# Performance work log

Measured on AMD Instinct MI355X. Metric: run time of the kernel, lower is better.

## Reference

```python
import jax, jax.numpy as jnp
from jax import lax
import numpy as np

D_MODEL = 2048
BATCH = 2
SEQ = 16384
DEPTH = 2

GRID_W = 64
CTX_LEN = 256
RET_HEADS = 8
RET_QK_DIM = D_MODEL // RET_HEADS
RET_V_DIM = D_MODEL // RET_HEADS
RET_WIDTH = RET_HEADS * RET_QK_DIM
RET_CHUNK = 128
ROPE_HALF = RET_QK_DIM // 2
ROPE_FREQS = ROPE_HALF // 2
ROPE_BASE = 10000.0
LRU_WIDTH = D_MODEL
LRU_BLOCKS = 8
LRU_BLOCK_DIM = LRU_WIDTH // LRU_BLOCKS
LRU_C = 8.0
CONV_W = 4
CONV_PAD = (2, 1)
FFN_HIDDEN = ((8 * D_MODEL // 3 + 255) // 256) * 256
NORM_EPS = 1e-6
IN_SIZES = (RET_WIDTH,) * 4 + (LRU_WIDTH,) * 2 + (D_MODEL,) * 2
IN_COLS = sum(IN_SIZES)


def _normal(key, shape, scale):
    return jax.random.normal(key, shape, jnp.float32) * scale


def rms_norm(x, g):
    xf = x.astype(jnp.float32)
    y = xf * lax.rsqrt(jnp.mean(xf * xf, axis=-1, keepdims=True) + NORM_EPS)
    return (y * g.astype(jnp.float32)).astype(x.dtype)


def head_norm(o, g):
    b, h, n, dv = o.shape
    of = o.astype(jnp.float32)
    mu = jnp.mean(of, axis=-1, keepdims=True)
    var = jnp.mean(jnp.square(of - mu), axis=-1, keepdims=True)
    y = (of - mu) * lax.rsqrt(var + NORM_EPS)
    y = y.transpose(0, 2, 1, 3).reshape(b, n, h * dv) * g.astype(jnp.float32)
    return y.astype(o.dtype)


def to_heads(t):
    b, n, _ = t.shape
    return t.reshape(b, n, RET_HEADS, -1).transpose(0, 2, 1, 3)


def rope_tables(row, col):
    inv = ROPE_BASE ** (-jnp.arange(ROPE_FREQS, dtype=jnp.float32) / ROPE_FREQS)
    ang_r = row[:, None] * inv[None, :]
    ang_c = col[:, None] * inv[None, :]
    return (jnp.cos(ang_r), jnp.sin(ang_r), jnp.cos(ang_c), jnp.sin(ang_c))


def apply_rope_2d(t, cos_r, sin_r, cos_c, sin_c):
    def rot(p, cs, sn):
        cs = cs.astype(p.dtype)
        sn = sn.astype(p.dtype)
        p1, p2 = p[..., :ROPE_FREQS], p[..., ROPE_FREQS:]
        return jnp.concatenate([p1 * cs - p2 * sn, p1 * sn + p2 * cs], axis=-1)
    return jnp.concatenate([rot(t[..., :ROPE_HALF], cos_r, sin_r),
                            rot(t[..., ROPE_HALF:], cos_c, sin_c)], axis=-1)


def retention_scan(q, k, v, log_g, s0):
    b, h, n, _ = q.shape
    dv = v.shape[-1]
    nc = n // RET_CHUNK

    def chunks(t):
        return t.reshape(b, h, nc, RET_CHUNK, t.shape[-1]).transpose(2, 0, 1, 3, 4)

    idx = jnp.arange(RET_CHUNK, dtype=jnp.float32)
    diff = idx[:, None] - idx[None, :]
    lg = log_g.astype(jnp.float32)
    causal = diff >= 0
    decay_in = jnp.where(causal[None], jnp.exp(jnp.where(causal, diff, 0.0)[None] * lg[:, None, None]), 0.0).astype(q.dtype)
    decay_q = jnp.exp((idx + 1.0)[None, :] * lg[:, None]).astype(q.dtype)
    decay_k = jnp.exp((RET_CHUNK - 1.0 - idx)[None, :] * lg[:, None]).astype(q.dtype)
    decay_s = jnp.exp(RET_CHUNK * lg).astype(q.dtype)

    def step(s, qkv):
        qc, kc, vc = qkv
        att = jnp.einsum('bhid,bhjd->bhij', qc, kc) * decay_in
        o = (jnp.einsum('bhij,bhje->bhie', att, vc)
             + jnp.einsum('bhid,bhde->bhie', qc, s) * decay_q[None, :, :, None])
        s = s * decay_s[None, :, None, None] + jnp.einsum('bhjd,bhje->bhde', kc * decay_k[None, :, :, None], vc)
        return s, o

    s_fin, o = lax.scan(step, s0, (chunks(q), chunks(k), chunks(v)))
    o = o.transpose(1, 2, 0, 3, 4).reshape(b, h, n, dv)
    return o, s_fin


def bidir_retention(q, k, v, log_g, s0_f, s0_b):
    o_f, s_f = retention_scan(q, k, v, log_g[0], s0_f)
    fl = lambda t: jnp.flip(t, axis=2)
    o_b, s_b = retention_scan(fl(q), fl(k), fl(v), log_g[1], s0_b)
    return o_f + fl(o_b), s_f, s_b


def dwconv(x, w, bias):
    y = lax.conv_general_dilated(x, w[:, None, :].astype(x.dtype), window_strides=(1,), padding=[CONV_PAD],
                                 dimension_numbers=('NWC', 'WIO', 'NWC'), feature_group_count=x.shape[-1])
    return y + bias.astype(x.dtype)


def rglru_scan(x, w_a, b_a, w_x, b_x, lam, h0):
    xf = x.astype(jnp.float32)
    b, n, w = xf.shape
    xb = xf.reshape(b, n, LRU_BLOCKS, LRU_BLOCK_DIM)
    r = jax.nn.sigmoid(jnp.einsum('bnki,kij->bnkj', xb, w_a.astype(jnp.float32)).reshape(b, n, w) + b_a.astype(jnp.float32))
    i = jax.nn.sigmoid(jnp.einsum('bnki,kij->bnkj', xb, w_x.astype(jnp.float32)).reshape(b, n, w) + b_x.astype(jnp.float32))
    log_a = -LRU_C * r * jax.nn.softplus(-lam.astype(jnp.float32))
    a = jnp.exp(log_a)
    u = jnp.sqrt(-jnp.expm1(2.0 * log_a)) * (i * xf)
    u = u.at[:, 0].add(a[:, 0] * h0)

    def comb(lhs, rhs):
        a1, b1 = lhs
        a2, b2 = rhs
        return a1 * a2, a2 * b1 + b2

    _, h = lax.associative_scan(comb, (a, u), axis=1)
    return h, h[:, -1]


def bidir_rglru(x, w_a, b_a, w_x, b_x, lam, h0_f, h0_b):
    h_f, hf_fin = rglru_scan(x, w_a[0], b_a[0], w_x[0], b_x[0], lam[0], h0_f)
    h_b, hb_fin = rglru_scan(jnp.flip(x, axis=1), w_a[1], b_a[1], w_x[1], b_x[1], lam[1], h0_b)
    return h_f + jnp.flip(h_b, axis=1), hf_fin, hb_fin


def token_mixer(h_lat, h_ctx, rope, w_in, b_in, ret_decay, ret_gn, conv_w, conv_b,
                lru_wa, lru_ba, lru_wx, lru_bx, lru_lambda, w_ret_o, w_lru_o, w_out, with_ctx):
    splits = [int(s) for s in np.cumsum(IN_SIZES)[:-1]]
    pl = jnp.split(h_lat @ w_in + b_in, splits, axis=-1)
    pc = jnp.split(h_ctx @ w_in + b_in, splits, axis=-1)
    b = h_lat.shape[0]

    log_g = jax.nn.log_sigmoid(ret_decay.astype(jnp.float32))
    k_scale = RET_QK_DIM ** -0.5
    qc, kc, vc = to_heads(pc[0]), to_heads(pc[1]) * k_scale, to_heads(pc[2])
    ql = apply_rope_2d(to_heads(pl[0]), *rope)
    kl = apply_rope_2d(to_heads(pl[1]), *rope) * k_scale
    vl = to_heads(pl[2])
    s0 = jnp.zeros((b, RET_HEADS, RET_QK_DIM, RET_V_DIM), qc.dtype)
    o_c, s_f, s_b = bidir_retention(qc, kc, vc, log_g, s0, s0)
    o_l, _, _ = bidir_retention(ql, kl, vl, log_g, s_f, s_b)

    xc = dwconv(pc[4], conv_w, conv_b)
    xl = dwconv(pl[4], conv_w, conv_b)
    h0 = jnp.zeros((b, LRU_WIDTH), jnp.float32)
    r_c, hf, hb = bidir_rglru(xc, lru_wa, lru_ba, lru_wx, lru_bx, lru_lambda, h0, h0)
    r_l, _, _ = bidir_rglru(xl, lru_wa, lru_ba, lru_wx, lru_bx, lru_lambda, hf, hb)

    def merge(o, p, r):
        y_r = jax.nn.silu(p[3]) * head_norm(o, ret_gn)
        y_l = r.astype(p[5].dtype) * jax.nn.gelu(p[5])
        y = jax.nn.sigmoid(p[6]) * (y_r @ w_ret_o) + jax.nn.sigmoid(p[7]) * (y_l @ w_lru_o)
        return y @ w_out

    y_lat = merge(o_l, pl, r_l)
    y_ctx = merge(o_c, pc, r_c) if with_ctx else None
    return y_lat, y_ctx


def swiglu(h, w_ffn_in, w_ffn_out):
    a, g = jnp.split(h @ w_ffn_in, 2, axis=-1)
    return (jax.nn.silu(a) * g) @ w_ffn_out


def setup_inputs(seed: int = 0) -> dict:
    key = jax.random.key(seed)
    ks = jax.random.split(key, 26)
    f32 = jnp.float32
    base = 1.0 - 2.0 ** (-5.0 - jnp.arange(RET_HEADS, dtype=f32))
    ret_decay = (jnp.broadcast_to(jnp.log(base) - jnp.log1p(-base), (DEPTH, 2, RET_HEADS))
                 + _normal(ks[12], (DEPTH, 2, RET_HEADS), 0.01))
    u = jax.random.uniform(ks[20], (DEPTH, 2, LRU_WIDTH), f32, 0.9, 0.999)
    s = u ** (1.0 / LRU_C)
    lru_lambda = jnp.log(s) - jnp.log1p(-s)
    return {
        'x': _normal(ks[0], (BATCH, SEQ, D_MODEL), 1.0),
        'c': _normal(ks[1], (BATCH, D_MODEL), 1.0),
        'ctx': _normal(ks[2], (BATCH, CTX_LEN, D_MODEL), 1.0),
        'c_ctx': _normal(ks[3], (D_MODEL,), 1.0),
        'w_mod': _normal(ks[4], (DEPTH, D_MODEL, 6 * D_MODEL), 0.5 * D_MODEL ** -0.5),
        'b_mod': _normal(ks[5], (DEPTH, 6 * D_MODEL), 0.02),
        'g_pre_mix': 1.0 + _normal(ks[6], (DEPTH, D_MODEL), 0.02),
        'g_post_mix': 1.0 + _normal(ks[7], (DEPTH, D_MODEL), 0.02),
        'g_pre_ffn': 1.0 + _normal(ks[8], (DEPTH, D_MODEL), 0.02),
        'g_post_ffn': 1.0 + _normal(ks[9], (DEPTH, D_MODEL), 0.02),
        'w_in': _normal(ks[10], (DEPTH, D_MODEL, IN_COLS), D_MODEL ** -0.5),
        'b_in': _normal(ks[11], (DEPTH, IN_COLS), 0.02),
        'ret_decay': ret_decay,
        'ret_gn': 1.0 + _normal(ks[13], (DEPTH, RET_WIDTH), 0.02),
        'conv_w': _normal(ks[14], (DEPTH, CONV_W, LRU_WIDTH), CONV_W ** -0.5),
        'conv_b': _normal(ks[15], (DEPTH, LRU_WIDTH), 0.02),
        'lru_wa': _normal(ks[16], (DEPTH, 2, LRU_BLOCKS, LRU_BLOCK_DIM, LRU_BLOCK_DIM), LRU_BLOCK_DIM ** -0.5),
        'lru_ba': _normal(ks[17], (DEPTH, 2, LRU_WIDTH), 0.02),
        'lru_wx': _normal(ks[18], (DEPTH, 2, LRU_BLOCKS, LRU_BLOCK_DIM, LRU_BLOCK_DIM), LRU_BLOCK_DIM ** -0.5),
        'lru_bx': _normal(ks[19], (DEPTH, 2, LRU_WIDTH), 0.02),
        'lru_lambda': lru_lambda,
        'w_ret_o': _normal(ks[21], (DEPTH, RET_WIDTH, D_MODEL), RET_WIDTH ** -0.5),
        'w_lru_o': _normal(ks[22], (DEPTH, LRU_WIDTH, D_MODEL), LRU_WIDTH ** -0.5),
        'w_out': _normal(ks[23], (DEPTH, D_MODEL, D_MODEL), D_MODEL ** -0.5),
        'w_ffn_in': _normal(ks[24], (DEPTH, D_MODEL, 2 * FFN_HIDDEN), D_MODEL ** -0.5),
        'w_ffn_out': _normal(ks[25], (DEPTH, FFN_HIDDEN, D_MODEL), FFN_HIDDEN ** -0.5),
    }


def reference(x, c, ctx, c_ctx, w_mod, b_mod, g_pre_mix, g_post_mix, g_pre_ffn, g_post_ffn,
              w_in, b_in, ret_decay, ret_gn, conv_w, conv_b, lru_wa, lru_ba, lru_wx, lru_bx,
              lru_lambda, w_ret_o, w_lru_o, w_out, w_ffn_in, w_ffn_out):
    n = x.shape[1]
    rows = n // GRID_W
    row = jnp.repeat(jnp.arange(rows, dtype=jnp.float32), GRID_W)
    col = jnp.tile(jnp.arange(GRID_W, dtype=jnp.float32), rows)
    rope = rope_tables(row, col)
    for l in range(DEPTH):
        with_ctx = l < DEPTH - 1
        m_lat = (jax.nn.silu(c) @ w_mod[l] + b_mod[l])[:, None, :]
        m_ctx = jax.nn.silu(c_ctx) @ w_mod[l] + b_mod[l]
        sh1, sc1, ga1, sh2, sc2, ga2 = jnp.split(m_lat, 6, axis=-1)
        csh1, csc1, cga1, csh2, csc2, cga2 = jnp.split(m_ctx, 6, axis=-1)

        h_lat = rms_norm(x, g_pre_mix[l]) * (1.0 + sc1) + sh1
        h_ctx = rms_norm(ctx, g_pre_mix[l]) * (1.0 + csc1) + csh1
        y_lat, y_ctx = token_mixer(h_lat, h_ctx, rope, w_in[l], b_in[l], ret_decay[l], ret_gn[l],
                                   conv_w[l], conv_b[l], lru_wa[l], lru_ba[l], lru_wx[l], lru_bx[l],
                                   lru_lambda[l], w_ret_o[l], w_lru_o[l], w_out[l], with_ctx)
        x = x + ga1 * rms_norm(y_lat, g_post_mix[l])
        f_lat = swiglu(rms_norm(x, g_pre_ffn[l]) * (1.0 + sc2) + sh2, w_ffn_in[l], w_ffn_out[l])
        x = x + ga2 * rms_norm(f_lat, g_post_ffn[l])

        if with_ctx:
# ... rest of the reference not shown
```

## Files before the change

kernel.hip:

```cpp
#include <hip/hip_runtime.h>
#include <cstdio>
#include <cstdint>

#ifndef MK_PER_PHASE
#define MK_PER_PHASE 0
#endif

#define LAS __attribute__((address_space(3)))
#define GAS __attribute__((address_space(1)))
typedef unsigned short bf16_t;
typedef short bf16x8 __attribute__((ext_vector_type(8)));
typedef float f32x4 __attribute__((ext_vector_type(4)));
typedef float f32x2 __attribute__((ext_vector_type(2)));
typedef unsigned u32x4 __attribute__((ext_vector_type(4)));
typedef unsigned u32x2 __attribute__((ext_vector_type(2)));

constexpr int DM = 2048, NBATCH = 2, SEQ = 16384, CTXL = 256, DEPTH = 2, NH = 8, HD = 256, FFH = 5632, INC = 16384;
constexpr int MLAT = NBATCH * SEQ, MCTX = NBATCH * CTXL;
constexpr int LCH = 128;
constexpr float EPS = 1e-6f;
constexpr size_t MiB = 1u << 20;
constexpr size_t WS_CTL = 0, CTL_ZERO_BYTES = 1 * MiB;
constexpr size_t WS_MOD = 1 * MiB;
constexpr size_t WS_ROPE = 2 * MiB;
// ... 358 lines not shown
                    const f32x4 cf0 = *(const f32x4*)cfp, cf1 = *(const f32x4*)(cfp + 4), cb0 = *(const f32x4*)cbp, cb1 = *(const f32x4*)(cbp + 4);
#pragma unroll
                    for (int mp = 0; mp < 2; ++mp) {
                    u32x4 hfw[2], afw[2], hbw[2], abw[2];
#pragma unroll
                    for (int mm = 0; mm < 2; ++mm) { const size_t off = (size_t)(row0 + ai * 128 + 2 * mp + mm) * DM + col0 + bj * 128;
                        hfw[mm] = *(const u32x4*)(HLf + off); afw[mm] = *(const u32x4*)(ACf + off); hbw[mm] = *(const u32x4*)(HLb + off); abw[mm] = *(const u32x4*)(ACb + off); }
#pragma unroll
                    for (int mm = 0; mm < 2; ++mm) { const int m = 2 * mp + mm;
                        const size_t off = (size_t)(row0 + ai * 128 + m) * DM + col0 + bj * 128;
                        const u32x4 hf = hfw[mm], af = afw[mm], hb = hbw[mm], ab = abw[mm];
                        f32x4 v0 = acc[ai][bj][m][0] + bv[bj][0], v1 = acc[ai][bj][m][1] + bv[bj][1];
#pragma unroll
                        for (int j = 0; j < 4; ++j) { v0[j] = fgelu(v0[j]); v1[j] = fgelu(v1[j]); }
                        const f32x4 r0 = (f32x4){bf_lo(hf.x) + bf_lo(hb.x), bf_hi(hf.x) + bf_hi(hb.x), bf_lo(hf.y) + bf_lo(hb.y), bf_hi(hf.y) + bf_hi(hb.y)}
                                       + (f32x4){bf_lo(af.x), bf_hi(af.x), bf_lo(af.y), bf_hi(af.y)} * cf0 + (f32x4){bf_lo(ab.x), bf_hi(ab.x), bf_lo(ab.y), bf_hi(ab.y)} * cb0;
                        const f32x4 r1 = (f32x4){bf_lo(hf.z) + bf_lo(hb.z), bf_hi(hf.z) + bf_hi(hb.z), bf_lo(hf.w) + bf_lo(hb.w), bf_hi(hf.w) + bf_hi(hb.w)}
                                       + (f32x4){bf_lo(af.z), bf_hi(af.z), bf_lo(af.w), bf_hi(af.w)} * cf1 + (f32x4){bf_lo(ab.z), bf_hi(ab.z), bf_lo(ab.w), bf_hi(ab.w)} * cb1;
                        v0 = v0 * r0; v1 = v1 * r1;
                        u32x4 w; w.x = cvt_pk_bf16(v0[0], v0[1]); w.y = cvt_pk_bf16(v0[2], v0[3]); w.z = cvt_pk_bf16(v1[0], v1[1]); w.w = cvt_pk_bf16(v1[2], v1[3]);
                        ST16(HLf + off, w);
                    }
                    }
                }
            }
        } else {
            const int slot = g == 4 ? 5 : g + 2;
            bf16_t* base = (bf16_t*)(slots + (size_t)slot * SLOT);
#pragma unroll
            for (int ai = 0; ai < 2; ++ai)
#pragma unroll
                for (int m = 0; m < 4; ++m) {
                    bf16_t* rowp = base + (size_t)(row0 + ai * 128 + m) * DM + col0;
#pragma unroll
                    for (int bj = 0; bj < 2; ++bj) {
                        f32x4 v0 = acc[ai][bj][m][0] + bv[bj][0], v1 = acc[ai][bj][m][1] + bv[bj][1];
                        if (g >= 6) {
#pragma unroll
                            for (int j = 0; j < 4; ++j) { v0[j] = fsigmoid(v0[j]); v1[j] = fsigmoid(v1[j]); }
                        }
                        u32x4 w; w.x = cvt_pk_bf16(v0[0], v0[1]); w.y = cvt_pk_bf16(v0[2], v0[3]); w.z = cvt_pk_bf16(v1[0], v1[1]); w.w = cvt_pk_bf16(v1[2], v1[3]);
                        ST16(rowp + bj * 128, w);
                    }
                }
        }
        return false;
    }
};

struct SchedGate { pg8::TileOrder T; const char* XL; const char* WG;
    __device__ __forceinline__ bool next(int i, UD& u) const { int pm, pn, seg; if (!T.tile(i, pm, pn, seg)) return false; u.pm = pm; u.pn = pn; u.seg = 0;
        const int k = (pn >> 1) & 7; u.A = XL + (size_t)pm * 256 * 4096 + k * 512; u.B = WG + (size_t)pn * 256 * 512; u.lda = 4096u; u.ldb = 512u; return true; } };
template <int CTRL> __device__ __forceinline__ float dpp_f(float idv, float v) { return __int_as_float(__builtin_amdgcn_update_dpp(__float_as_int(idv), __float_as_int(v), CTRL, 0xF, 0xF, false)); }
template <bool BWD> __device__ __forceinline__ void row_scan(float& P, float& H, float& Pe, float& He) {
#define RS_STEP(d) { const float Pn = dpp_f<(BWD ? 0x100 : 0x110) | (d)>(1.0f, P), Hn = dpp_f<(BWD ? 0x100 : 0x110) | (d)>(0.0f, H); H = P * Hn + H; P = P * Pn; }
    RS_STEP(1) RS_STEP(2) RS_STEP(4) RS_STEP(8)
#undef RS_STEP
    Pe = dpp_f<(BWD ? 0x100 : 0x110) | 1>(1.0f, P); He = dpp_f<(BWD ? 0x100 : 0x110) | 1>(0.0f, H);
}
struct EpiGate {
    static constexpr bool PERMA = true;
    const bf16_t* XL; bf16_t* HL0; bf16_t* HL1; bf16_t* AC0; bf16_t* AC1; float* PT; float* HT; const float* ba; const float* bx; const float* cl;
    template <bool BWD> __device__ __forceinline__ void run(f32x4 (&acc)[2][2][4][2], const UD& u, int wr, int wc, int fr, int fq) const {
        const int dir = BWD ? 1 : 0, k = (u.pn >> 1) & 7, half = u.pn & 1;
        const int ch0 = 256 * k + 128 * half + 32 * wc + 8 * fq, row0 = u.pm * 256 + wr * 64 + 4 * fr;
        bf16_t* hl = BWD ? HL1 : HL0; bf16_t* ac = BWD ? AC1 : AC0;
#pragma unroll
        for (int ai = 0; ai < 2; ++ai) {
            u32x4 xw[4];
#pragma unroll
            for (int m = 0; m < 4; ++m) xw[m] = *(const u32x4*)(XL + (size_t)(row0 + ai * 128 + m) * DM + ch0);
            unsigned pkh[2][4][2], pka[2][4][2];
#pragma unroll
            for (int n = 0; n < 2; ++n) {
                const f32x4 bav = *(const f32x4*)(ba + dir * DM + ch0 + 4 * n), bxv = *(const f32x4*)(bx + dir * DM + ch0 + 4 * n), clv = *(const f32x4*)(cl + dir * DM + ch0 + 4 * n);
                f32x4 pt, ht;
#pragma unroll
                for (int jp = 0; jp < 2; ++jp) {
                    float av[4][2], uv[4][2];
#pragma unroll
                    for (int m = 0; m < 4; ++m) {
                        const unsigned xx = n ? (jp ? xw[m].w : xw[m].z) : (jp ? xw[m].y : xw[m].x);
#pragma unroll
                        for (int jj = 0; jj < 2; ++jj) { const int j = 2 * jp + jj;
                            const float r = fsigmoid(acc[ai][0][m][n][j] + bav[j]), ig = fsigmoid(acc[ai][1][m][n][j] + bxv[j]);
                            const float a = __builtin_amdgcn_exp2f(r * clv[j] * 1.44269504089f);
                            av[m][jj] = a; uv[m][jj] = __builtin_amdgcn_sqrtf(fmaxf(1.0f - a * a, 0.f)) * ig * (jj ? bf_hi(xx) : bf_lo(xx)); }
                    }
#pragma unroll
                    for (int jj = 0; jj < 2; ++jj) {
                        float P = 1.0f, H = 0.0f;
#pragma unroll
                        for (int q = 0; q < 4; ++q) { const int m = BWD ? 3 - q : q; H = av[m][jj] * H + uv[m][jj]; P = P * av[m][jj]; uv[m][jj] = H; av[m][jj] = P; }
                        float Pe, He; row_scan<BWD>(P, H, Pe, He);
                        pt[2 * jp + jj] = P; ht[2 * jp + jj] = H;
#pragma unroll
                        for (int m = 0; m < 4; ++m) { uv[m][jj] = uv[m][jj] + av[m][jj] * He; av[m][jj] = av[m][jj] * Pe; }
                    }
#pragma unroll
                    for (int m = 0; m < 4; ++m) { pkh[n][m][jp] = cvt_pk_bf16(uv[m][0], uv[m][1]); pka[n][m][jp] = cvt_pk_bf16(av[m][0], av[m][1]); }
                }
                if (fr == (BWD ? 0 : 15)) { const size_t o = ((size_t)(dir * 256 + u.pm * 4 + ai * 2 + wr)) * DM + ch0 + 4 * n; *(f32x4*)(PT + o) = pt; *(f32x4*)(HT + o) = ht; }
            }
#pragma unroll
            for (int m = 0; m < 4; ++m) {
                const size_t off = (size_t)(row0 + ai * 128 + m) * DM + ch0;
                u32x4 w1, w2; w1.x = pkh[0][m][0]; w1.y = pkh[0][m][1]; w1.z = pkh[1][m][0]; w1.w = pkh[1][m][1]; w2.x = pka[0][m][0]; w2.y = pka[0][m][1]; w2.z = pka[1][m][0]; w2.w = pka[1][m][1];
                *(u32x4*)(hl + off) = w1; *(u32x4*)(ac + off) = w2;
            }
        }
    }
    __device__ __forceinline__ bool operator()(f32x4 (&acc)[2][2][4][2], const UD& u, int wr, int wc, int fr, int fq) const {
        if ((u.pn >> 4) == 0) run<false>(acc, u, wr, wc, fr, fq); else run<true>(acc, u, wr, wc, fr, fq);
        return false;
    }
};

struct SchedAtt { pg8::TileOrder T; const char* Q; const char* K;
    __device__ __forceinline__ bool next(int i, UD& u) const { int pm, pn, seg; if (!T.tile(i, pm, pn, seg)) return false; u.pm = pm; u.pn = pn; u.seg = 0;
        u.A = Q + (size_t)pm * 256 * 4096 + pn * 512; u.B = K + (size_t)pm * 256 * 4096 + pn * 512; u.lda = 4096u; u.ldb = 4096u; return true; } };
struct EpiAtt {
    static constexpr bool PERMA = false;
    bf16_t* P; const float* lg2;
    __device__ __forceinline__ bool operator()(f32x4 (&acc)[2][2][4][2], const UD& u, int wr, int wc, int fr, int fq) const {
        const float l2f = lg2[u.pn], l2b = lg2[8 + u.pn];
        bf16_t* base = P + (size_t)(u.pm * 8 + u.pn) * 65536;
#pragma unroll
        for (int ai = 0; ai < 2; ++ai)
#pragma unroll
            for (int m = 0; m < 4; ++m) {
                const int i = ai * 128 + wr * 64 + m * 16 + fr;
#pragma unroll
                for (int bj = 0; bj < 2; ++bj) {
                    const int j0 = bj * 128 + wc * 32 + 8 * fq;
                    float o[8];
#pragma unroll
                    for (int n = 0; n < 2; ++n)
#pragma unroll
                        for (int j = 0; j < 4; ++j) { const int d = i - (j0 + 4 * n + j);
// ... 90 lines not shown
                for (int bj = 0; bj < 2; ++bj) {
                    const size_t off = (size_t)(row0 + ai * 128 + m * 16) * DM + col0 + bj * 128;
                    const u32x4 g7w = *(const u32x4*)(G7 + off);
                    const float g7[8] = {bf_lo(g7w.x), bf_hi(g7w.x), bf_lo(g7w.y), bf_hi(g7w.y), bf_lo(g7w.z), bf_hi(g7w.z), bf_lo(g7w.w), bf_hi(g7w.w)};
                    if (u.seg == 0) {
                        const u32x4 g6w = *(const u32x4*)(G6 + off);
                        const float g6[8] = {bf_lo(g6w.x), bf_hi(g6w.x), bf_lo(g6w.y), bf_hi(g6w.y), bf_lo(g6w.z), bf_hi(g6w.z), bf_lo(g6w.w), bf_hi(g6w.w)};
#pragma unroll
                        for (int n = 0; n < 2; ++n)
#pragma unroll
                            for (int j = 0; j < 4; ++j) acc[ai][bj][m][n][j] *= g6[4 * n + j] * __builtin_amdgcn_rcpf(fmaxf(g7[4 * n + j], 1e-30f));
                    } else {
                        float o[8];
#pragma unroll
                        for (int n = 0; n < 2; ++n)
#pragma unroll
                            for (int j = 0; j < 4; ++j) o[4 * n + j] = acc[ai][bj][m][n][j] * g7[4 * n + j];
                        u32x4 w; w.x = cvt_pk_bf16(o[0], o[1]); w.y = cvt_pk_bf16(o[2], o[3]); w.z = cvt_pk_bf16(o[4], o[5]); w.w = cvt_pk_bf16(o[6], o[7]);
                        ST16(YM + off, w);
                    }
                }
        return u.seg == 0;
    }
};

struct SchedPlain { pg8::TileOrder T; const char* A; const char* B; unsigned lda, ldb;
    __device__ __forceinline__ bool next(int i, UD& u) const { int pm, pn, seg; if (!T.tile(i, pm, pn, seg)) return false; u.pm = pm; u.pn = pn; u.seg = 0;
        u.A = A + (size_t)pm * 256 * lda; u.B = B + (size_t)pn * 256 * ldb; u.lda = lda; u.ldb = ldb; return true; } };
struct EpiPlain {
    static constexpr bool PERMA = false;
    bf16_t* C; int ldc;
    __device__ __forceinline__ bool operator()(f32x4 (&acc)[2][2][4][2], const UD& u, int wr, int wc, int fr, int fq) const {
        const int row0 = u.pm * 256 + wr * 64 + fr, col0 = u.pn * 256 + wc * 32 + 8 * fq;
#pragma unroll
        for (int ai = 0; ai < 2; ++ai)
#pragma unroll
            for (int m = 0; m < 4; ++m)
#pragma unroll
                for (int bj = 0; bj < 2; ++bj) { const f32x4 v0 = acc[ai][bj][m][0], v1 = acc[ai][bj][m][1];
                    u32x4 w; w.x = cvt_pk_bf16(v0[0], v0[1]); w.y = cvt_pk_bf16(v0[2], v0[3]); w.z = cvt_pk_bf16(v1[0], v1[1]); w.w = cvt_pk_bf16(v1[2], v1[3]);
                    ST16(C + (size_t)(row0 + ai * 128 + m * 16) * ldc + col0 + bj * 128, w); }
        return false;
    }
};
struct EpiFfn1 {
    static constexpr bool PERMA = false;
    bf16_t* Fo;
    __device__ __forceinline__ bool operator()(f32x4 (&acc)[2][2][4][2], const UD& u, int wr, int wc, int fr, int fq) const {
        const int row0 = u.pm * 256 + wr * 64 + fr, col0 = u.pn * 128 + wc * 32 + 8 * fq;
#pragma unroll
        for (int ai = 0; ai < 2; ++ai)
#pragma unroll
            for (int m = 0; m < 4; ++m) {
                float o[8];
#pragma unroll
                for (int n = 0; n < 2; ++n)
#pragma unroll
                    for (int j = 0; j < 4; ++j) o[4 * n + j] = fsilu(acc[ai][0][m][n][j]) * acc[ai][1][m][n][j];
                u32x4 w; w.x = cvt_pk_bf16(o[0], o[1]); w.y = cvt_pk_bf16(o[2], o[3]); w.z = cvt_pk_bf16(o[4], o[5]); w.w = cvt_pk_bf16(o[6], o[7]);
                ST16(Fo + (size_t)(row0 + ai * 128 + m * 16) * FFH + col0, w);
            }
        return false;
    }
};

__device__ __forceinline__ int rowmap(int kind, int n) {
    if (kind == 0) { if (n < 4096) { const int f = n & 255; const int p = (f & 128) + 32 * ((f >> 4) & 3) + 8 * ((f >> 2) & 3) + 4 * ((f >> 6) & 1) + (f & 3); return (n & ~255) + p; } return n; }
    if (kind == 2) { const int part = n >= FFH ? 1 : 0, cn = n - part * FFH; return (cn >> 7) * 256 + part * 128 + (cn & 127); }
    if (kind == 3 || kind == 4) { return (n >> 7) * 256 + (kind == 4 ? 128 : 0) + (n & 127); }
    return n;
}
__device__ __forceinline__ void transpose_item(const float* W, int K, int N, bf16_t* WT, int kind, LAS float* scr, int item, int lane) {
    const int nblk = N / 32, kb = item / nblk, nb = item % nblk, k0 = 64 * kb, n0 = 32 * nb;
#pragma unroll 8
    for (int i = 0; i < 32; ++i) { const int kk = 2 * i + (lane >> 5); scr[kk * 33 + (lane & 31)] = W[(size_t)(k0 + kk) * N + n0 + (lane & 31)]; }
    asm volatile("s_waitcnt lgkmcnt(0)" ::: "memory");
    const int c = lane & 7;
#pragma unroll
    for (int j = 0; j < 4; ++j) { const int n = (lane >> 3) + 8 * j; const LAS float* s = scr + (8 * c) * 33 + n;
        u32x4 o; o.x = cvt_pk_bf16(s[0 * 33], s[1 * 33]); o.y = cvt_pk_bf16(s[2 * 33], s[3 * 33]); o.z = cvt_pk_bf16(s[4 * 33], s[5 * 33]); o.w = cvt_pk_bf16(s[6 * 33], s[7 * 33]);
        *(u32x4*)(WT + (size_t)rowmap(kind, n0 + n) * K + k0 + 8 * c) = o; }
    asm volatile("s_waitcnt lgkmcnt(0)" ::: "memory");
}
__device__ __forceinline__ void weights_phase(const Frame& F, int l) {
    LAS float* scr = (LAS float*)(F.lds + F.wave * 16384);
    const float* w_in = inp(F, 10) + (size_t)l * DM * INC; const float* w_ro = inp(F, 21) + (size_t)l * DM * DM; const float* w_lo = inp(F, 22) + (size_t)l * DM * DM; const float* w_out = inp(F, 23) + (size_t)l * DM * DM;
    const float* w_f1 = inp(F, 24) + (size_t)l * DM * 2 * FFH; const float* w_f2 = inp(F, 25) + (size_t)l * FFH * DM;
    const float* wa = inp(F, 16) + (size_t)l * 2 * 8 * 65536; const float* wx = inp(F, 18) + (size_t)l * 2 * 8 * 65536;
    constexpr int I_IN = (DM / 64) * (INC / 32), I_SQ = (DM / 64) * (DM / 32), I_F1 = (DM / 64) * (2 * FFH / 32), I_F2 = (FFH / 64) * (DM / 32), I_G = 4 * 8;
    constexpr int NITEMS = I_IN + 3 * I_SQ + I_F1 + I_F2 + 32 * I_G;
    for (int it = F.gw; it < NITEMS; it += F.NGW) {
        int r = it;
        if (r < I_IN) { transpose_item(w_in, DM, INC, (bf16_t*)(F.ws + WS_WIN), 0, scr, r, F.lane); continue; } r -= I_IN;
        if (r < I_SQ) { transpose_item(w_ro, DM, DM, (bf16_t*)(F.ws + WS_WRO), 1, scr, r, F.lane); continue; } r -= I_SQ;
        if (r < I_SQ) { transpose_item(w_lo, DM, DM, (bf16_t*)(F.ws + WS_WLO), 1, scr, r, F.lane); continue; } r -= I_SQ;
        if (r < I_SQ) { transpose_item(w_out, DM, DM, (bf16_t*)(F.ws + WS_WOUT), 1, scr, r, F.lane); continue; } r -= I_SQ;
        if (r < I_F1) { transpose_item(w_f1, DM, 2 * FFH, (bf16_t*)(F.ws + WS_WF1), 2, scr, r, F.lane); continue; } r -= I_F1;
        if (r < I_F2) { transpose_item(w_f2, FFH, DM, (bf16_t*)(F.ws + WS_WF2), 1, scr, r, F.lane); continue; } r -= I_F2;
        { const int mat = r / I_G, sub = r % I_G;
            const int which = mat >> 4, dk = mat & 15;
            transpose_item((which ? wx : wa) + (size_t)dk * 65536, 256, 256, (bf16_t*)(F.ws + WS_WG) + (size_t)dk * 2 * 256 * 256, which ? 4 : 3, scr, sub, F.lane); }
    }
    float* vec = (float*)(F.ws + WS_VEC);
    const float* b_in = inp(F, 11) + (size_t)l * INC; const float* lam = inp(F, 20) + (size_t)l * 2 * DM; const float* rdec = inp(F, 12) + (size_t)l * 16;
    for (int i = F.gtid; i < INC; i += F.NT) vec[VEC_BINP + rowmap(0, i)] = b_in[i];
    for (int i = F.gtid; i < 2 * DM; i += F.NT) { const float x = -lam[i]; const float sp = x > 15.f ? x : flog1p(fexp(x)); vec[VEC_CL + i] = -8.0f * sp; }
    for (int i = F.gtid; i < 16; i += F.NT) { const float x = rdec[i]; const float ls = x < -15.f ? x : -flog1p(fexp(-x)); vec[VEC_LG2 + i] = ls * 1.44269504089f; }
}
__device__ __forceinline__ void mod_partial_phase(const Frame& F) {
    float* modp = (float*)slotp(F, 10);
    const float* c = inp(F, 1); const float* cctx = inp(F, 3);
    for (int it = blockIdx.x; it < 2 * 6 * 32; it += F.G) {
// ... 61 lines not shown
        }
    }
}
__device__ __forceinline__ void rows_phase_upfront(const Frame& F, const float* xin, float* xout, const bf16_t* y, bf16_t* hout, int nrows, int rows_per_vec, int vec0,
                                           const float* va  , const float* vb  , const float* vc  ) {
    const int half = rows_per_vec / 2;
    for (int it = F.gw; it < nrows / 2; it += F.NGW) {
        const int blk = it / half, r0 = 2 * it, r1 = r0 + 1;
        const int v = vec0 + blk; const float* pa = va + (size_t)v * 12288; const float* pb = vb + (size_t)v * 12288; const float* pc = vc + (size_t)v * 12288;
        const int c0 = F.lane * 4;
        f32x4 x0[8], x1[8]; u32x2 w0[8], w1[8]; f32x4 a[8], b[8], sh[8];
#pragma unroll
        for (int j = 0; j < 8; ++j) { x0[j] = *(const f32x4*)(xin + (size_t)r0 * DM + 256 * j + c0); x1[j] = *(const f32x4*)(xin + (size_t)r1 * DM + 256 * j + c0); }
        if (y) {
#pragma unroll
            for (int j = 0; j < 8; ++j) { w0[j] = *(const u32x2*)(y + (size_t)r0 * DM + 256 * j + c0); w1[j] = *(const u32x2*)(y + (size_t)r1 * DM + 256 * j + c0); }
#pragma unroll
            for (int j = 0; j < 8; ++j) a[j] = *(const f32x4*)(pa + 256 * j + c0);
        }
        if (y) asm volatile("" : "+v"(w0[0]), "+v"(w0[1]), "+v"(w0[2]), "+v"(w0[3]), "+v"(w0[4]), "+v"(w0[5]), "+v"(w0[6]), "+v"(w0[7]), "+v"(w1[0]), "+v"(w1[1]), "+v"(w1[2]), "+v"(w1[3]), "+v"(w1[4]), "+v"(w1[5]), "+v"(w1[6]), "+v"(w1[7]) :: "memory");
        else asm volatile("" ::: "memory");
        if (y) {
            float s0 = 0.f, s1 = 0.f;
#pragma unroll
            for (int j = 0; j < 8; ++j) { const float p0 = bf_lo(w0[j].x), p1 = bf_hi(w0[j].x), p2 = bf_lo(w0[j].y), p3 = bf_hi(w0[j].y), t0 = bf_lo(w1[j].x), t1 = bf_hi(w1[j].x), t2 = bf_lo(w1[j].y), t3 = bf_hi(w1[j].y);
                s0 += (p0 * p0 + p1 * p1) + (p2 * p2 + p3 * p3); s1 += (t0 * t0 + t1 * t1) + (t2 * t2 + t3 * t3); }
            const float q0 = __builtin_amdgcn_rsqf(wave_sum(s0) * (1.0f / DM) + EPS), q1 = __builtin_amdgcn_rsqf(wave_sum(s1) * (1.0f / DM) + EPS);
#pragma unroll
            for (int j = 0; j < 8; ++j) { const int c = 256 * j + c0;
                const f32x4 y0 = (f32x4){bf_lo(w0[j].x), bf_hi(w0[j].x), bf_lo(w0[j].y), bf_hi(w0[j].y)}, y1 = (f32x4){bf_lo(w1[j].x), bf_hi(w1[j].x), bf_lo(w1[j].y), bf_hi(w1[j].y)};
                x0[j] = x0[j] + a[j] * (y0 * q0); x1[j] = x1[j] + a[j] * (y1 * q1);
                *(f32x4*)(xout + (size_t)r0 * DM + c) = x0[j]; *(f32x4*)(xout + (size_t)r1 * DM + c) = x1[j]; }
        }
        if (hout) {
#pragma unroll
            for (int j = 0; j < 8; ++j) { b[j] = *(const f32x4*)(pb + 256 * j + c0); sh[j] = *(const f32x4*)(pc + 256 * j + c0); }
            asm volatile("" ::: "memory");
            float s0 = 0.f, s1 = 0.f;
#pragma unroll
            for (int j = 0; j < 8; ++j) { s0 += (x0[j].x * x0[j].x + x0[j].y * x0[j].y) + (x0[j].z * x0[j].z + x0[j].w * x0[j].w); s1 += (x1[j].x * x1[j].x + x1[j].y * x1[j].y) + (x1[j].z * x1[j].z + x1[j].w * x1[j].w); }
            const float q0 = __builtin_amdgcn_rsqf(wave_sum(s0) * (1.0f / DM) + EPS), q1 = __builtin_amdgcn_rsqf(wave_sum(s1) * (1.0f / DM) + EPS);
#pragma unroll
            for (int j = 0; j < 8; ++j) { const int c = 256 * j + c0;
                const f32x4 h0 = (x0[j] * q0) * b[j] + sh[j], h1 = (x1[j] * q1) * b[j] + sh[j]; u32x2 u0, u1; u0.x = cvt_pk_bf16(h0.x, h0.y); u0.y = cvt_pk_bf16(h0.z, h0.w); u1.x = cvt_pk_bf16(h1.x, h1.y); u1.y = cvt_pk_bf16(h1.z, h1.w);
                *(u32x2*)(hout + (size_t)r0 * DM + c) = u0; *(u32x2*)(hout + (size_t)r1 * DM + c) = u1; }
        }
    }
}
__device__ __forceinline__ void ctx_add_partial(const Frame& F, bf16_t* y0, const bf16_t* y1) {
    for (int it = F.gw; it < MCTX / 2; it += F.NGW) {
#pragma unroll
        for (int h = 0; h < 2; ++h) { const size_t rb = (size_t)(it + h * (MCTX / 2)) * DM;
#pragma unroll
            for (int q = 0; q < 4; ++q) { const size_t off = rb + (size_t)(q * 64 + F.lane) * 8; const u32x4 a = *(const u32x4*)(y0 + off), b = *(const u32x4*)(y1 + off), c2 = *(const u32x4*)(y1 + 2 * MiB + off), d = *(const u32x4*)(y1 + 4 * MiB + off); u32x4 w;
                w.x = cvt_pk_bf16((bf_lo(a.x) + bf_lo(b.x)) + (bf_lo(c2.x) + bf_lo(d.x)), (bf_hi(a.x) + bf_hi(b.x)) + (bf_hi(c2.x) + bf_hi(d.x))); w.y = cvt_pk_bf16((bf_lo(a.y) + bf_lo(b.y)) + (bf_lo(c2.y) + bf_lo(d.y)), (bf_hi(a.y) + bf_hi(b.y)) + (bf_hi(c2.y) + bf_hi(d.y)));
                w.z = cvt_pk_bf16((bf_lo(a.z) + bf_lo(b.z)) + (bf_lo(c2.z) + bf_lo(d.z)), (bf_hi(a.z) + bf_hi(b.z)) + (bf_hi(c2.z) + bf_hi(d.z))); w.w = cvt_pk_bf16((bf_lo(a.w) + bf_lo(b.w)) + (bf_lo(c2.w) + bf_lo(d.w)), (bf_hi(a.w) + bf_hi(b.w)) + (bf_hi(c2.w) + bf_hi(d.w))); *(u32x4*)(y0 + off) = w; } }
    }
    asm volatile("s_waitcnt vmcnt(0)" ::: "memory");
}
__device__ __forceinline__ void conv_phase(const Frame& F, const bf16_t* P4, bf16_t* XL, int Mp, int rps, const float* cw, const float* cb) {
    for (int it = F.gtid; it < (Mp / 8) * 256; it += F.NT) {
        const int rb = it >> 8, cg = it & 255, row0 = rb * 8, t0 = row0 % rps;
        float w[4][8], bias[8];
#pragma unroll
        for (int j = 0; j < 4; ++j) { const f32x4 w0 = *(const f32x4*)(cw + j * DM + cg * 8), w1 = *(const f32x4*)(cw + j * DM + cg * 8 + 4); w[j][0] = w0.x; w[j][1] = w0.y; w[j][2] = w0.z; w[j][3] = w0.w; w[j][4] = w1.x; w[j][5] = w1.y; w[j][6] = w1.z; w[j][7] = w1.w; }
        { const f32x4 b0 = *(const f32x4*)(cb + cg * 8), b1 = *(const f32x4*)(cb + cg * 8 + 4); bias[0] = b0.x; bias[1] = b0.y; bias[2] = b0.z; bias[3] = b0.w; bias[4] = b1.x; bias[5] = b1.y; bias[6] = b1.z; bias[7] = b1.w; }
        u32x4 win[11];
#pragma unroll
        for (int r = 0; r < 11; ++r) { const int tt = t0 + r - 2; win[r] = (tt >= 0 && tt < rps) ? *(const u32x4*)(P4 + (size_t)(row0 + r - 2) * DM + cg * 8) : (u32x4){0u, 0u, 0u, 0u}; }
#pragma unroll
        for (int r = 0; r < 8; ++r) {
            float o[8];
#pragma unroll
            for (int z = 0; z < 8; ++z) o[z] = bias[z];
#pragma unroll
            for (int j = 0; j < 4; ++j) { const u32x4 xw = win[r + j];
                o[0] += bf_lo(xw.x) * w[j][0]; o[1] += bf_hi(xw.x) * w[j][1]; o[2] += bf_lo(xw.y) * w[j][2]; o[3] += bf_hi(xw.y) * w[j][3]; o[4] += bf_lo(xw.z) * w[j][4]; o[5] += bf_hi(xw.z) * w[j][5]; o[6] += bf_lo(xw.w) * w[j][6]; o[7] += bf_hi(xw.w) * w[j][7]; }
            u32x4 wv; wv.x = cvt_pk_bf16(o[0], o[1]); wv.y = cvt_pk_bf16(o[2], o[3]); wv.z = cvt_pk_bf16(o[4], o[5]); wv.w = cvt_pk_bf16(o[6], o[7]);
            *(u32x4*)(XL + (size_t)(row0 + r) * DM + cg * 8) = wv;
        }
    }
}
__device__ __forceinline__ void lru_reduce_phase(const Frame& F, const bf16_t* LAf, const bf16_t* Uf, const bf16_t* LAb, const bf16_t* Ub, int Mp) {
    const int nch = Mp / LCH; float* PS = (float*)(F.ws + WS_PS); float* HE = (float*)(F.ws + WS_HE);
    for (int it = F.gtid; it < 2 * nch * 1024; it += F.NT) {
        const int dir = it / (nch * 1024), c = (it >> 10) % nch, cp = it & 1023;
        const bf16_t* la = (dir ? LAb : LAf) + (size_t)c * LCH * DM + 2 * cp; const bf16_t* uu = (dir ? Ub : Uf) + (size_t)c * LCH * DM + 2 * cp;
        float h0 = 0.f, h1 = 0.f, p0 = 0.f, p1 = 0.f;
#pragma unroll 8
        for (int r = 0; r < LCH; ++r) { const int rr = dir ? LCH - 1 - r : r; const unsigned lw = *(const unsigned*)(la + (size_t)rr * DM), uw = *(const unsigned*)(uu + (size_t)rr * DM);
            const float l0 = bf_lo(lw), l1 = bf_hi(lw); p0 += l0; p1 += l1; h0 = fexp(l0) * h0 + bf_lo(uw); h1 = fexp(l1) * h1 + bf_hi(uw); }
        *(f32x2*)(PS + (size_t)(dir * 128 + c) * DM + 2 * cp) = (f32x2){p0, p1}; *(f32x2*)(HE + (size_t)(dir * 128 + c) * DM + 2 * cp) = (f32x2){h0, h1};
    }
}
__device__ __forceinline__ void lru_final_phase(const Frame& F, const bf16_t* LAf, bf16_t* Uf, const bf16_t* LAb, const bf16_t* Ub, const bf16_t* G5, const Pass& ps) {
    const int nch = ps.Mp / LCH, cps = ps.rps / LCH; const float* PS = (const float*)(F.ws + WS_PS); const float* HE = (const float*)(F.ws + WS_HE); float* HST = (float*)(F.ws + WS_HST);
    for (int it = F.gtid; it < nch * 1024; it += F.NT) {
        const int c = it >> 10, cp = it & 1023, seq = c / cps, cl = c % cps, bidx = ps.is_ctx ? seq : ps.batch;
        float h0 = 0.f, h1 = 0.f;
        if (!ps.is_ctx) { const f32x2 s = *(const f32x2*)(HST + (size_t)(bidx * 2 + 0) * DM + 2 * cp); h0 = s.x; h1 = s.y; }
        for (int cc = seq * cps; cc < c; ++cc) { const f32x2 p = *(const f32x2*)(PS + (size_t)cc * DM + 2 * cp), e = *(const f32x2*)(HE + (size_t)cc * DM + 2 * cp); h0 = fexp(p.x) * h0 + e.x; h1 = fexp(p.y) * h1 + e.y; }
        const size_t base = (size_t)c * LCH * DM + 2 * cp;
#pragma unroll 8
        for (int r = 0; r < LCH; ++r) { const unsigned lw = *(const unsigned*)(LAf + base + (size_t)r * DM), uw = *(const unsigned*)(Uf + base + (size_t)r * DM);
            h0 = fexp(bf_lo(lw)) * h0 + bf_lo(uw); h1 = fexp(bf_hi(lw)) * h1 + bf_hi(uw); *(unsigned*)(Uf + base + (size_t)r * DM) = cvt_pk_bf16(h0, h1); }
        if (ps.is_ctx && cl == cps - 1) *(f32x2*)(HST + (size_t)(bidx * 2 + 0) * DM + 2 * cp) = (f32x2){h0, h1};
        h0 = 0.f; h1 = 0.f;
        if (!ps.is_ctx) { const f32x2 s = *(const f32x2*)(HST + (size_t)(bidx * 2 + 1) * DM + 2 * cp); h0 = s.x; h1 = s.y; }
        for (int cc = seq * cps + cps - 1; cc > c; --cc) { const f32x2 p = *(const f32x2*)(PS + (size_t)(128 + cc) * DM + 2 * cp), e = *(const f32x2*)(HE + (size_t)(128 + cc) * DM + 2 * cp); h0 = fexp(p.x) * h0 + e.x; h1 = fexp(p.y) * h1 + e.y; }
// ... 163 lines not shown
        if (RUN) {
            if (lx > 0) { const int l = lx - 1; if (PHON(19)) { LOCALS;
                const bool more = (l_ + 1 < DEPTH); const float* modn = mod + (size_t)(more ? l_ + 1 : l_) * 3 * 12288;
                rows_phase(F, args.out, args.out, (const bf16_t*)slotp(F, 6), more ? (bf16_t*)(F.ws + WS_HLAT) : nullptr, MLAT, SEQ, 0, modl + 5 * DM, modn, modn + DM);
                if (more) { ctx_add_partial(F, (bf16_t*)slotp(F, 9), (const bf16_t*)slotp(F, 10)); }
                if (more) rows_phase(F, (const float*)(F.ws + WS_CTXS), (float*)(F.ws + WS_CTXS), (const bf16_t*)slotp(F, 9), (bf16_t*)(F.ws + WS_HCTX), MCTX, MCTX, 2, modl + 5 * DM, modn, modn + DM); } }
            if (lx < DEPTH) { const int l = lx; if (PHON(1)) for (int rep_ = 0; rep_ < NREP(1); ++rep_) { LOCALS;
                weights_phase(F, l_);
                if (l_ == 0) {
                    rows_phase(F, inp(F, 0), nullptr, nullptr, (bf16_t*)(F.ws + WS_HLAT), MLAT, SEQ, 0, modl, modl, modl + DM);
                    rows_phase(F, inp(F, 2), nullptr, nullptr, (bf16_t*)(F.ws + WS_HCTX), MCTX, MCTX, 2, modl, modl, modl + DM);
                } } }
        } ENDPH;
        if (lx == DEPTH) break;
        const int l = lx;

        for (int px = 0; px <= 3; ++px) {
            if (RUN) { for (int step_ = 0; step_ < 2; ++step_) { const bool thin_ = ((step_ ^ (int)(blockIdx.x >> 3)) & 1) == 0;
                if (thin_) { if (px > 0) { const int pi = px - 1; if (PHON(16)) { PASSLOCALS; if (ps.full) rows_phase_upfront(F, ps.xin, ps.xout, SL(10), (bf16_t*)ps.H, ps.Mp, ps.Mp, ps.vec, modl + 2 * DM, modl + 3 * DM, modl + 4 * DM); } } }
                else { if (px < 3) { const int pi = px; if (PHON(2)) for (int rep_ = 0; rep_ < NREP(2); ++rep_) { PASSLOCALS; SchedIn S{{nM, 32, 1, F.G, c}, (const char*)ps.H, (const char*)(F.ws + WS_WIN), 0};
                    EpiIn E{slotp(F, 0), vec + VEC_BINP, (const float*)(F.ws + WS_ROPE), vec + VEC_LG2, (const float*)(F.ws + WS_STATS), inp(F, 13) + l_ * DM, (const float*)(F.ws + WS_HT), ps.rope, ps.rps, ps.Mp};
                    pg8::gemm_phase(F.lds, F.tid, 32, S, E); } } }
            } } ENDPH;
            if (px == 3) break;
            const int pi = px;
            if (RUN) { for (int step_ = 0; step_ < 2; ++step_) { const bool thin_ = ((step_ ^ (int)(blockIdx.x >> 3)) & 1) == 0;
                if (thin_) { if (PHON(3)) for (int rep_ = 0; rep_ < NREP(3); ++rep_) { PASSLOCALS; conv_phase(F, SL(5), SL(7), ps.Mp, ps.rps, inp(F, 14) + l_ * 4 * DM, inp(F, 15) + l_ * DM); } }
                else {
                if (PHON(8)) for (int rep_ = 0; rep_ < NREP(8); ++rep_) { PASSLOCALS; SchedAtt S{{nM, 8, 1, F.G, c}, (const char*)SL(0), (const char*)SL(1)}; EpiAtt E{SL(8), vec + VEC_LG2}; pg8::gemm_phase(F.lds, F.tid, 4, S, E); }
                if (PHON(9)) for (int rep_ = 0; rep_ < NREP(9); ++rep_) { PASSLOCALS; SchedDS S{{nM, 16, 1, F.G, c}, (const char*)SL(4), (const char*)SL(2), (const char*)SL(3), ldT}; EpiDS E{SL(9), SL(10)}; pg8::gemm_phase(F.lds, F.tid, 4, S, E); }
                } } } ENDPH;
            if (RUN) { for (int step_ = 0; step_ < 2; ++step_) { const bool thin_ = ((step_ ^ (int)(blockIdx.x >> 3)) & 1) == 0;
                if (thin_) { if (PHON(10)) { PASSLOCALS; state_scan_phase(F, SL(9), SL(10), ps, vec + VEC_LG2); } }
                else { if (PHON(4)) for (int rep_ = 0; rep_ < NREP(4); ++rep_) { PASSLOCALS; SchedGate S{{nM, 32, 1, F.G, c}, (const char*)SL(7), (const char*)(F.ws + WS_WG)};
                    EpiGate E{SL(7), SL(5), SL(2), SL(1), SL(3), (float*)(F.ws + WS_PT), (float*)(F.ws + WS_HT), inp(F, 17) + l_ * 2 * DM, inp(F, 19) + l_ * 2 * DM, vec + VEC_CL};
                    pg8::gemm_phase(F.lds, F.tid, 4, S, E); } }
            } } ENDPH;
            if (RUN) {
                if (PHON(5)) { PASSLOCALS; lru_carry_phase(F, ps); }
                if (PHON(11)) for (int rep_ = 0; rep_ < NREP(11); ++rep_) { PASSLOCALS; if (ps.full) { SchedOut S{{nM, 8, 3, F.G, c}, (const char*)SL(0), (const char*)SL(9), (const char*)SL(10), (const char*)SL(8), (const char*)SL(4), ldT}; EpiOut E{SL(7), (float*)(F.ws + WS_STATS), vec + VEC_LG2}; pg8::gemm_phase(F.lds, F.tid, 4, S, E); } }
            } ENDPH;
            if (RUN) {
                if (PHON(12)) { PASSLOCALS; if (ps.full) { SchedIn S{{nM, 32, 1, F.G, c}, (const char*)ps.H, (const char*)(F.ws + WS_WIN), 1};
                    EpiIn E{slotp(F, 0), vec + VEC_BINP, (const float*)(F.ws + WS_ROPE), vec + VEC_LG2, (const float*)(F.ws + WS_STATS), inp(F, 13) + l_ * DM, (const float*)(F.ws + WS_HT), 0, ps.rps, ps.Mp};
                    pg8::gemm_phase(F.lds, F.tid, 32, S, E); } }
            } ENDPH;
            if (RUN) { if (PHON(14)) for (int rep_ = 0; rep_ < NREP(14); ++rep_) { PASSLOCALS; if (ps.full) { SchedMerge S{{nM, 8, 2, F.G, c}, (const char*)SL(7), (const char*)SL(5), (const char*)(F.ws + WS_WRO), (const char*)(F.ws + WS_WLO)}; EpiMerge E{SL(8), SL(9), SL(0)};
                pg8::gemm_phase(F.lds, F.tid, 32, S, E); } } } ENDPH;
            if (RUN) { if (PHON(15)) for (int rep_ = 0; rep_ < NREP(15); ++rep_) { PASSLOCALS; if (ps.full) { SchedPlain S{{nM, 8, 1, F.G, c}, (const char*)SL(0), (const char*)(F.ws + WS_WOUT), 4096u, 4096u}; EpiPlain E{SL(10), DM}; pg8::gemm_phase(F.lds, F.tid, 32, S, E); } } } ENDPH;
        }
        if (RUN) { if (PHON(17)) for (int rep_ = 0; rep_ < NREP(17); ++rep_) { LOCALS; const int nparts = (l_ + 1 < DEPTH) ? 2 : 1; for (int part = 0; part < nparts; ++part) {
            const char* Hp = part ? (const char*)(F.ws + WS_HCTX) : (const char*)(F.ws + WS_HLAT); const int nM = part ? MCTX / 256 : MLAT / 256;
            SchedPlain S{{nM, 44, 1, F.G, c}, Hp, (const char*)(F.ws + WS_WF1), 4096u, 4096u}; EpiFfn1 E{(bf16_t*)slotp(F, part ? 8 : 0)}; pg8::gemm_phase(F.lds, F.tid, 32, S, E); } } } ENDPH;
        if (RUN) { if (PHON(18)) for (int rep_ = 0; rep_ < NREP(18); ++rep_) { LOCALS; const int nparts = (l_ + 1 < DEPTH) ? 5 : 1; for (int part = 0; part < nparts; ++part) {
            const int nM = part ? MCTX / 256 : MLAT / 256, kh = part ? part - 1 : 0; const int cc = (F.G >= 64) ? (c + F.G - 16 * kh) % F.G : c;
            SchedPlain S{{nM, 8, 1, F.G, cc}, (const char*)slotp(F, part ? 8 : 0) + (size_t)kh * 22 * 128, (const char*)(F.ws + WS_WF2) + (size_t)kh * 22 * 128, (unsigned)FFH * 2u, (unsigned)FFH * 2u};
            EpiPlain E{part == 0 ? (bf16_t*)slotp(F, 6) : kh == 0 ? (bf16_t*)slotp(F, 9) : (bf16_t*)(slotp(F, 10) + (size_t)(kh - 1) * 4 * MiB), DM}; pg8::gemm_phase(F.lds, F.tid, part ? 22 : 88, S, E); } } } ENDPH;
    }
#undef RUN
#undef ENDPH
}

extern "C" void kernel_launch(void* const* d_in, const int* in_sizes, int n_in, void* d_out, int out_size, void* d_ws, size_t ws_size, hipStream_t stream) {
    static int grid = 0;
    if (grid == 0) {
        if (n_in != 26 || ws_size < WS_END) { fprintf(stderr, "kernel_launch: need 26 inputs and >= %zu bytes of workspace (got %d, %zu)\n", (size_t)WS_END, n_in, ws_size); grid = -1; return; }
        int dev = 0, cus = 0, per_cu = 0;
        if (hipGetDevice(&dev) != hipSuccess || hipDeviceGetAttribute(&cus, hipDeviceAttributeMultiprocessorCount, dev) != hipSuccess) { grid = -1; return; }
        if (hipFuncSetAttribute((const void*)mk_fwd, hipFuncAttributeMaxDynamicSharedMemorySize, LDS_BYTES) != hipSuccess) { fprintf(stderr, "kernel_launch: hipFuncSetAttribute failed\n"); grid = -1; return; }
        if (hipOccupancyMaxActiveBlocksPerMultiprocessor(&per_cu, (const void*)mk_fwd, 512, LDS_BYTES) != hipSuccess || per_cu < 1) fprintf(stderr, "kernel_launch: occupancy query reports %d\n", per_cu);
        (void)hipGetLastError();
        grid = cus;
    }
    if (grid < 0) return;
    (void)hipMemsetAsync((char*)d_ws + WS_CTL, 0, CTL_ZERO_BYTES, stream);
    Args a{};
    for (int i = 0; i < 26; ++i) a.in[i] = (const float*)d_in[i];
    a.out = (float*)d_out; a.ws = (unsigned char*)d_ws;
#if MK_PER_PHASE
    for (int k = 0; k < 128; ++k) { a.ph_lo = k; a.ph_hi = k + 1; hipLaunchKernelGGL(mk_fwd, dim3(grid), dim3(512), LDS_BYTES, stream, a); }
#else
    a.ph_lo = 0; a.ph_hi = 1 << 20;
    hipLaunchKernelGGL(mk_fwd, dim3(grid), dim3(512), LDS_BYTES, stream, a);
#endif
}
```

Baseline: 12.28 ms.

## Streamline gate/FFN epilogue math and halve context FFN2 split-K

Rewrites the RG-LRU row scan to use zero-filled DPP with bound_ctrl, carrying P-1 so the identity value needs no extra move. It folds the log2(e) constants into the bias loads, replacing sigmoid with exp2 plus rcp. The FFN1 SwiGLU epilogue gets the same vectorised exp2/rcp treatment. The context FFN2 split-K drops from 4 to 2 parts, so the later reduction sums two partial buffers instead of four; this means fewer tiny tiles and less reduction traffic, but each context tile carries a longer K loop.

```diff
diff --git a/kernel.hip b/kernel.hip
--- a/kernel.hip
+++ b/kernel.hip
@@ -434,11 +434,13 @@
     __device__ __forceinline__ bool next(int i, UD& u) const { int pm, pn, seg; if (!T.tile(i, pm, pn, seg)) return false; u.pm = pm; u.pn = pn; u.seg = 0;
         const int k = (pn >> 1) & 7; u.A = XL + (size_t)pm * 256 * 4096 + k * 512; u.B = WG + (size_t)pn * 256 * 512; u.lda = 4096u; u.ldb = 512u; return true; } };
 template <int CTRL> __device__ __forceinline__ float dpp_f(float idv, float v) { return __int_as_float(__builtin_amdgcn_update_dpp(__float_as_int(idv), __float_as_int(v), CTRL, 0xF, 0xF, false)); }
+template <int CTRL> __device__ __forceinline__ float dpp_z(float v) { return __int_as_float(__builtin_amdgcn_update_dpp(0, __float_as_int(v), CTRL, 0xF, 0xF, true)); }
 template <bool BWD> __device__ __forceinline__ void row_scan(float& P, float& H, float& Pe, float& He) {
-#define RS_STEP(d) { const float Pn = dpp_f<(BWD ? 0x100 : 0x110) | (d)>(1.0f, P), Hn = dpp_f<(BWD ? 0x100 : 0x110) | (d)>(0.0f, H); H = P * Hn + H; P = P * Pn; }
+    float D = P - 1.0f;
+#define RS_STEP(d) { const float Dn = dpp_z<(BWD ? 0x100 : 0x110) | (d)>(D), Hn = dpp_z<(BWD ? 0x100 : 0x110) | (d)>(H); H = __builtin_fmaf(P, Hn, H); P = __builtin_fmaf(P, Dn, P); D = P - 1.0f; }
     RS_STEP(1) RS_STEP(2) RS_STEP(4) RS_STEP(8)
 #undef RS_STEP
-    Pe = dpp_f<(BWD ? 0x100 : 0x110) | 1>(1.0f, P); He = dpp_f<(BWD ? 0x100 : 0x110) | 1>(0.0f, H);
+    Pe = dpp_z<(BWD ? 0x100 : 0x110) | 1>(D) + 1.0f; He = dpp_z<(BWD ? 0x100 : 0x110) | 1>(H);
 }
 struct EpiGate {
     static constexpr bool PERMA = true;
@@ -455,7 +457,7 @@
             unsigned pkh[2][4][2], pka[2][4][2];
 #pragma unroll
             for (int n = 0; n < 2; ++n) {
-                const f32x4 bav = *(const f32x4*)(ba + dir * DM + ch0 + 4 * n), bxv = *(const f32x4*)(bx + dir * DM + ch0 + 4 * n), clv = *(const f32x4*)(cl + dir * DM + ch0 + 4 * n);
+                const f32x4 bav = *(const f32x4*)(ba + dir * DM + ch0 + 4 * n) * -1.44269504089f, bxv = *(const f32x4*)(bx + dir * DM + ch0 + 4 * n) * -1.44269504089f, clv = *(const f32x4*)(cl + dir * DM + ch0 + 4 * n) * 1.44269504089f;
                 f32x4 pt, ht;
 #pragma unroll
                 for (int jp = 0; jp < 2; ++jp) {
@@ -465,8 +467,8 @@
                         const unsigned xx = n ? (jp ? xw[m].w : xw[m].z) : (jp ? xw[m].y : xw[m].x);
 #pragma unroll
                         for (int jj = 0; jj < 2; ++jj) { const int j = 2 * jp + jj;
-                            const float r = fsigmoid(acc[ai][0][m][n][j] + bav[j]), ig = fsigmoid(acc[ai][1][m][n][j] + bxv[j]);
-                            const float a = __builtin_amdgcn_exp2f(r * clv[j] * 1.44269504089f);
+                            const float r = __builtin_amdgcn_rcpf(1.0f + __builtin_amdgcn_exp2f(__builtin_fmaf(acc[ai][0][m][n][j], -1.44269504089f, bav[j]))), ig = __builtin_amdgcn_rcpf(1.0f + __builtin_amdgcn_exp2f(__builtin_fmaf(acc[ai][1][m][n][j], -1.44269504089f, bxv[j])));
+                            const float a = __builtin_amdgcn_exp2f(r * clv[j]);
                             av[m][jj] = a; uv[m][jj] = __builtin_amdgcn_sqrtf(fmaxf(1.0f - a * a, 0.f)) * ig * (jj ? bf_hi(xx) : bf_lo(xx)); }
                     }
 #pragma unroll
@@ -663,12 +665,12 @@
         for (int ai = 0; ai < 2; ++ai)
 #pragma unroll
             for (int m = 0; m < 4; ++m) {
-                float o[8];
-#pragma unroll
-                for (int n = 0; n < 2; ++n)
-#pragma unroll
-                    for (int j = 0; j < 4; ++j) o[4 * n + j] = fsilu(acc[ai][0][m][n][j]) * acc[ai][1][m][n][j];
-                u32x4 w; w.x = cvt_pk_bf16(o[0], o[1]); w.y = cvt_pk_bf16(o[2], o[3]); w.z = cvt_pk_bf16(o[4], o[5]); w.w = cvt_pk_bf16(o[6], o[7]);
+                f32x4 o[2];
+#pragma unroll
+                for (int n = 0; n < 2; ++n) { const f32x4 av = acc[ai][0][m][n], bv = acc[ai][1][m][n]; f32x4 t = av * -1.44269504089f;
+                    t = (f32x4){__builtin_amdgcn_exp2f(t.x), __builtin_amdgcn_exp2f(t.y), __builtin_amdgcn_exp2f(t.z), __builtin_amdgcn_exp2f(t.w)}; t = t + 1.0f;
+                    t = (f32x4){__builtin_amdgcn_rcpf(t.x), __builtin_amdgcn_rcpf(t.y), __builtin_amdgcn_rcpf(t.z), __builtin_amdgcn_rcpf(t.w)}; o[n] = (av * bv) * t; }
+                u32x4 w; w.x = cvt_pk_bf16(o[0].x, o[0].y); w.y = cvt_pk_bf16(o[0].z, o[0].w); w.z = cvt_pk_bf16(o[1].x, o[1].y); w.w = cvt_pk_bf16(o[1].z, o[1].w);
                 ST16(Fo + (size_t)(row0 + ai * 128 + m * 16) * FFH + col0, w);
             }
         return false;
@@ -836,9 +838,9 @@
 #pragma unroll
         for (int h = 0; h < 2; ++h) { const size_t rb = (size_t)(it + h * (MCTX / 2)) * DM;
 #pragma unroll
-            for (int q = 0; q < 4; ++q) { const size_t off = rb + (size_t)(q * 64 + F.lane) * 8; const u32x4 a = *(const u32x4*)(y0 + off), b = *(const u32x4*)(y1 + off), c2 = *(const u32x4*)(y1 + 2 * MiB + off), d = *(const u32x4*)(y1 + 4 * MiB + off); u32x4 w;
-                w.x = cvt_pk_bf16((bf_lo(a.x) + bf_lo(b.x)) + (bf_lo(c2.x) + bf_lo(d.x)), (bf_hi(a.x) + bf_hi(b.x)) + (bf_hi(c2.x) + bf_hi(d.x))); w.y = cvt_pk_bf16((bf_lo(a.y) + bf_lo(b.y)) + (bf_lo(c2.y) + bf_lo(d.y)), (bf_hi(a.y) + bf_hi(b.y)) + (bf_hi(c2.y) + bf_hi(d.y)));
-                w.z = cvt_pk_bf16((bf_lo(a.z) + bf_lo(b.z)) + (bf_lo(c2.z) + bf_lo(d.z)), (bf_hi(a.z) + bf_hi(b.z)) + (bf_hi(c2.z) + bf_hi(d.z))); w.w = cvt_pk_bf16((bf_lo(a.w) + bf_lo(b.w)) + (bf_lo(c2.w) + bf_lo(d.w)), (bf_hi(a.w) + bf_hi(b.w)) + (bf_hi(c2.w) + bf_hi(d.w))); *(u32x4*)(y0 + off) = w; } }
+            for (int q = 0; q < 4; ++q) { const size_t off = rb + (size_t)(q * 64 + F.lane) * 8; const u32x4 a = *(const u32x4*)(y0 + off), b = *(const u32x4*)(y1 + off); u32x4 w;
+                w.x = cvt_pk_bf16(bf_lo(a.x) + bf_lo(b.x), bf_hi(a.x) + bf_hi(b.x)); w.y = cvt_pk_bf16(bf_lo(a.y) + bf_lo(b.y), bf_hi(a.y) + bf_hi(b.y));
+                w.z = cvt_pk_bf16(bf_lo(a.z) + bf_lo(b.z), bf_hi(a.z) + bf_hi(b.z)); w.w = cvt_pk_bf16(bf_lo(a.w) + bf_lo(b.w), bf_hi(a.w) + bf_hi(b.w)); *(u32x4*)(y0 + off) = w; } }
     }
     asm volatile("s_waitcnt vmcnt(0)" ::: "memory");
 }
@@ -1108,10 +1110,9 @@
         if (RUN) { if (PHON(17)) for (int rep_ = 0; rep_ < NREP(17); ++rep_) { LOCALS; const int nparts = (l_ + 1 < DEPTH) ? 2 : 1; for (int part = 0; part < nparts; ++part) {
             const char* Hp = part ? (const char*)(F.ws + WS_HCTX) : (const char*)(F.ws + WS_HLAT); const int nM = part ? MCTX / 256 : MLAT / 256;
             SchedPlain S{{nM, 44, 1, F.G, c}, Hp, (const char*)(F.ws + WS_WF1), 4096u, 4096u}; EpiFfn1 E{(bf16_t*)slotp(F, part ? 8 : 0)}; pg8::gemm_phase(F.lds, F.tid, 32, S, E); } } } ENDPH;
-        if (RUN) { if (PHON(18)) for (int rep_ = 0; rep_ < NREP(18); ++rep_) { LOCALS; const int nparts = (l_ + 1 < DEPTH) ? 5 : 1; for (int part = 0; part < nparts; ++part) {
-            const int nM = part ? MCTX / 256 : MLAT / 256, kh = part ? part - 1 : 0; const int cc = (F.G >= 64) ? (c + F.G - 16 * kh) % F.G : c;
-            SchedPlain S{{nM, 8, 1, F.G, cc}, (const char*)slotp(F, part ? 8 : 0) + (size_t)kh * 22 * 128, (const char*)(F.ws + WS_WF2) + (size_t)kh * 22 * 128, (unsigned)FFH * 2u, (unsigned)FFH * 2u};
-            EpiPlain E{part == 0 ? (bf16_t*)slotp(F, 6) : kh == 0 ? (bf16_t*)slotp(F, 9) : (bf16_t*)(slotp(F, 10) + (size_t)(kh - 1) * 4 * MiB), DM}; pg8::gemm_phase(F.lds, F.tid, part ? 22 : 88, S, E); } } } ENDPH;
+        if (RUN) { if (PHON(18)) for (int rep_ = 0; rep_ < NREP(18); ++rep_) { LOCALS; const int nparts = (l_ + 1 < DEPTH) ? 3 : 1; for (int part = 0; part < nparts; ++part) {
+            const int nM = part ? MCTX / 256 : MLAT / 256, kh = part == 2 ? 1 : 0; const int cc = (kh && F.G >= 32) ? (c + F.G - 16) % F.G : c;
+            SchedPlain S{{nM, 8, 1, F.G, cc}, (const char*)slotp(F, part ? 8 : 0) + (size_t)kh * 44 * 128, (const char*)(F.ws + WS_WF2) + (size_t)kh * 44 * 128, (unsigned)FFH * 2u, (unsigned)FFH * 2u}; EpiPlain E{(bf16_t*)slotp(F, part ? 9 + kh : 6), DM}; pg8::gemm_phase(F.lds, F.tid, part ? 44 : 88, S, E); } } } ENDPH;
     }
 #undef RUN
 #undef ENDPH
```

Result: no change. 12.26 ms, median of 2 (-0.2%).
